# Kernel tuning notes

Measured on AMD Instinct MI355X. Metric: run time of the kernel, lower is better.

The kernel has to match this reference:

```python
import math
import jax, jax.numpy as jnp
from jax import lax
import numpy as np

D_MODEL = 1024
BATCH = 16
SEQ = 256
DEPTH = 2
DEC_BATCH = 2
DEC_SEQ = 2048
PAST_LEN = 512

GRID_W = 64
ROPE_BASE = 10000.0
QB = 128
CONV_W = 256
CONV_K = 3
DIFF_HEADS = 4
DIFF_DK = 32
DIFF_DV = 2 * DIFF_DK
DIFF_WIDTH = DIFF_HEADS * DIFF_DV
DIFF_QK_COLS = DIFF_HEADS * 2 * DIFF_DK
DIFF_SCALE = DIFF_DK ** -0.5
MLA_HEADS = 8
MLA_Q_RANK = 384
MLA_KV_RANK = 256
MLA_NOPE = 64
MLA_ROPE = 32
MLA_V = 64
MLA_QK = MLA_NOPE + MLA_ROPE
MLA_WIDTH = MLA_HEADS * MLA_V
MLA_SCALE = MLA_QK ** -0.5
MIX_WIDTH = CONV_W + DIFF_WIDTH + MLA_WIDTH
IN_SIZES = (CONV_W, CONV_W, CONV_W, DIFF_QK_COLS, DIFF_QK_COLS, DIFF_WIDTH, MLA_Q_RANK, MLA_KV_RANK, MLA_ROPE)
IN_COLS = 3 * CONV_W + 2 * DIFF_QK_COLS + DIFF_WIDTH + MLA_Q_RANK + MLA_KV_RANK + MLA_ROPE
D_FF = ((8 * D_MODEL // 3 + 255) // 256) * 256
DEEPNORM_ALPHA = (2 * DEPTH) ** 0.25
DEEPNORM_BETA = (8 * DEPTH) ** -0.25


def layer_norm(x, g, b, eps=1e-5):
    xf = x.astype(jnp.float32)
    mu = jnp.mean(xf, axis=-1, keepdims=True)
    var = jnp.mean(jnp.square(xf - mu), axis=-1, keepdims=True)
    return ((xf - mu) * lax.rsqrt(var + eps)).astype(x.dtype) * g + b


def rms_norm(x, w, eps=1e-6):
    xf = x.astype(jnp.float32)
    ms = jnp.mean(jnp.square(xf), axis=-1, keepdims=True)
    return (xf * lax.rsqrt(ms + eps)).astype(x.dtype) * w


def rope_1d(x, pos):
    half = x.shape[-1] // 2
    freqs = ROPE_BASE ** (-jnp.arange(half, dtype=jnp.float32) / half)
    ang = pos.astype(jnp.float32)[:, None] * freqs[None, :]
    cos = jnp.cos(ang).astype(x.dtype)
    sin = jnp.sin(ang).astype(x.dtype)
    x1, x2 = x[..., :half], x[..., half:]
    return jnp.concatenate([x1 * cos - x2 * sin, x1 * sin + x2 * cos], axis=-1)


def axial_rope(x, n_tokens):
    rows = n_tokens // GRID_W
    row = jnp.repeat(jnp.arange(rows), GRID_W)
    col = jnp.tile(jnp.arange(GRID_W), rows)
    h = x.shape[-1] // 2
    return jnp.concatenate([rope_1d(x[..., :h], row), rope_1d(x[..., h:], col)], axis=-1)


def map_query_blocks(fn, q):
    s = q.shape[-2]
    nb = s // QB
    qb = jnp.moveaxis(q.reshape(q.shape[:-2] + (nb, QB, q.shape[-1])), -3, 0)
    o = lax.map(fn, qb)
    o = jnp.moveaxis(o, 0, -3)
    return o.reshape(o.shape[:-3] + (s, o.shape[-1]))


def short_conv(u, w):
    up = jnp.pad(u, ((0, 0), (1, 1), (0, 0)))
    return up[:, :-2] * w[0] + up[:, 1:-1] * w[1] + up[:, 2:] * w[2]


def mixers(h, lp, lam, lam_init, ctx_cache):
    bsz, s, _ = h.shape
    offs = [int(o) for o in np.cumsum(IN_SIZES)[:-1]]
    proj = jnp.einsum("bsd,de->bse", h, lp["w_in"])
    a_x, a_b, a_c, d_q, d_k, d_v, m_cq, m_ckv, m_kpe = jnp.split(proj, offs, axis=-1)

    y_a = a_b * short_conv(a_c * a_x, lp["conv_w"])

    q = d_q.reshape(bsz, s, DIFF_HEADS, 2, DIFF_DK).transpose(0, 2, 3, 1, 4)
    k = d_k.reshape(bsz, s, DIFF_HEADS, 2, DIFF_DK).transpose(0, 2, 3, 1, 4)
    v = d_v.reshape(bsz, s, DIFF_HEADS, DIFF_DV).transpose(0, 2, 1, 3)

    cq = rms_norm(m_cq, lp["q_norm_w"])
    qc = jnp.einsum("bsr,re->bse", cq, lp["w_uq"]).reshape(bsz, s, MLA_HEADS, MLA_QK).transpose(0, 2, 1, 3)
    q_nope, q_pe = qc[..., :MLA_NOPE], qc[..., MLA_NOPE:]
    ckv = rms_norm(m_ckv, lp["kv_norm_w"])
    kpe = m_kpe

    if ctx_cache is None:
        new_ctx = (k, v, ckv, kpe)
        k_all, v_all, ckv_all, kpe_all = k, v, ckv, kpe
    else:
        q = axial_rope(q, s)
        k = axial_rope(k, s)
        q_pe = axial_rope(q_pe, s)
        kpe = axial_rope(kpe, s)
        ck, cv, cckv, ckpe = ctx_cache
        k_all = jnp.concatenate([k, ck], axis=3)
        v_all = jnp.concatenate([v, cv], axis=2)
        ckv_all = jnp.concatenate([ckv, cckv], axis=1)
        kpe_all = jnp.concatenate([kpe, ckpe], axis=1)
        new_ctx = None
    n_keys = ckv_all.shape[1]

    def diff_block(qb):
        sc = jnp.einsum("bhmqd,bhmkd->bhmqk", qb, k_all).astype(jnp.float32) * DIFF_SCALE
        p = jax.nn.softmax(sc, axis=-1)
        a = p[:, :, 0] - lam * p[:, :, 1]
        return jnp.einsum("bhqk,bhkd->bhqd", a.astype(v_all.dtype), v_all)

    o_b = map_query_blocks(diff_block, q)
    o_b = rms_norm(o_b, lp["diff_norm_w"]) * (1.0 - lam_init)
    y_b = o_b.transpose(0, 2, 1, 3).reshape(bsz, s, DIFF_WIDTH)

    kv = jnp.einsum("bnr,re->bne", ckv_all, lp["w_ukv"]).reshape(bsz, n_keys, MLA_HEADS, MLA_NOPE + MLA_V).transpose(0, 2, 1, 3)
    k_m = jnp.concatenate([kv[..., :MLA_NOPE], jnp.broadcast_to(kpe_all[:, None], (bsz, MLA_HEADS, n_keys, MLA_ROPE))], axis=-1)
    v_m = kv[..., MLA_NOPE:]
    q_m = jnp.concatenate([q_nope, q_pe], axis=-1)

    def mla_block(qb):
        sc = jnp.einsum("bhqd,bhkd->bhqk", qb, k_m).astype(jnp.float32) * MLA_SCALE
        p = jax.nn.softmax(sc, axis=-1)
        return jnp.einsum("bhqk,bhkd->bhqd", p.astype(v_m.dtype), v_m)

    o_c = map_query_blocks(mla_block, q_m)
    y_c = o_c.transpose(0, 2, 1, 3).reshape(bsz, s, MLA_WIDTH)

    y = jnp.einsum("bse,ed->bsd", jnp.concatenate([y_a, y_b, y_c], axis=-1), lp["w_out"])
    return y, new_ctx


def layer(x, cond, lp, layer_idx, ctx_cache):
    mod = jax.nn.silu(cond) @ lp["w_ada"] + lp["b_ada"]
    mod = mod.reshape((-1, 1, mod.shape[-1]))
    sh1, sc1, g1, sh2, sc2, g2 = jnp.split(mod, 6, axis=-1)
    lam_init = 0.8 - 0.6 * math.exp(-0.3 * layer_idx)
    lam = (jnp.exp(jnp.sum(lp["lam_q1"].astype(jnp.float32) * lp["lam_k1"].astype(jnp.float32)))
           - jnp.exp(jnp.sum(lp["lam_q2"].astype(jnp.float32) * lp["lam_k2"].astype(jnp.float32)))
           + lam_init)
    y, new_ctx = mixers(x * (1.0 + sc1) + sh1, lp, lam, lam_init, ctx_cache)
    x = layer_norm(DEEPNORM_ALPHA * x + g1 * y, lp["ln1_g"], lp["ln1_b"])
    hf = x * (1.0 + sc2) + sh2
    f = (jax.nn.silu(hf @ lp["w_ff1"]) * (hf @ lp["w_ff3"])) @ lp["w_ff2"]
    x = layer_norm(DEEPNORM_ALPHA * x + g2 * f, lp["ln2_g"], lp["ln2_b"])
    return x, new_ctx


def setup_inputs(seed: int = 0) -> dict:
    key = jax.random.key(seed)
    ks = jax.random.split(key, 32)
    f32 = jnp.float32
    L = DEPTH
    D = D_MODEL

    def nrm(k, shape, s):
        return jax.random.normal(k, shape, f32) * s

    return {
        "x_prompt": nrm(ks[0], (BATCH, SEQ, D), 1.0),
        "x_sample": nrm(ks[1], (DEC_BATCH, DEC_SEQ, D), 1.0),
        "cache_diff_k": nrm(ks[2], (DEC_BATCH, L, DIFF_HEADS, 2, PAST_LEN, DIFF_DK), 1.0),
        "cache_diff_v": nrm(ks[3], (DEC_BATCH, L, DIFF_HEADS, PAST_LEN, DIFF_DV), 1.0),
        "cache_mla_ckv": nrm(ks[4], (DEC_BATCH, L, PAST_LEN, MLA_KV_RANK), 1.0),
        "cache_mla_kpe": nrm(ks[5], (DEC_BATCH, L, PAST_LEN, MLA_ROPE), 1.0),
        "c": nrm(ks[6], (DEC_BATCH, D), 1.0),
        "c_ctx": nrm(ks[7], (D,), 1.0),
        "w_ada": nrm(ks[8], (L, D, 6 * D), D ** -0.5),
        "b_ada": nrm(ks[9], (L, 6 * D), 0.02),
        "w_in": nrm(ks[10], (L, D, IN_COLS), D ** -0.5),
        "conv_w": nrm(ks[11], (L, CONV_K, CONV_W), CONV_K ** -0.5),
        "lam_q1": nrm(ks[12], (L, DIFF_DK), 0.1),
        "lam_k1": nrm(ks[13], (L, DIFF_DK), 0.1),
        "lam_q2": nrm(ks[14], (L, DIFF_DK), 0.1),
        "lam_k2": nrm(ks[15], (L, DIFF_DK), 0.1),
        "diff_norm_w": 1.0 + nrm(ks[16], (L, DIFF_DV), 0.02),
        "q_norm_w": 1.0 + nrm(ks[17], (L, MLA_Q_RANK), 0.02),
        "w_uq": nrm(ks[18], (L, MLA_Q_RANK, MLA_HEADS * MLA_QK), MLA_Q_RANK ** -0.5),
        "kv_norm_w": 1.0 + nrm(ks[19], (L, MLA_KV_RANK), 0.02),
        "w_ukv": nrm(ks[20], (L, MLA_KV_RANK, MLA_HEADS * (MLA_NOPE + MLA_V)), MLA_KV_RANK ** -0.5),
        "w_out": nrm(ks[21], (L, MIX_WIDTH, D), MIX_WIDTH ** -0.5 * DEEPNORM_BETA),
        "ln1_g": 1.0 + nrm(ks[22], (L, D), 0.02),
        "ln1_b": nrm(ks[23], (L, D), 0.02),
        "w_ff1": nrm(ks[24], (L, D, D_FF), D ** -0.5),
        "w_ff3": nrm(ks[25], (L, D, D_FF), D ** -0.5),
        "w_ff2": nrm(ks[26], (L, D_FF, D), D_FF ** -0.5 * DEEPNORM_BETA),
        "ln2_g": 1.0 + nrm(ks[27], (L, D), 0.02),
        "ln2_b": nrm(ks[28], (L, D), 0.02),
    }


def reference(x_prompt, x_sample, cache_diff_k, cache_diff_v, cache_mla_ckv, cache_mla_kpe, c, c_ctx,
              w_ada, b_ada, w_in, conv_w, lam_q1, lam_k1, lam_q2, lam_k2, diff_norm_w, q_norm_w, w_uq,
              kv_norm_w, w_ukv, w_out, ln1_g, ln1_b, w_ff1, w_ff3, w_ff2, ln2_g, ln2_b):
    xp = x_prompt
    xs = x_sample
    st_k, st_v, st_ckv, st_kpe = [], [], [], []
    for l in range(DEPTH):
        lp = {
            "w_ada": w_ada[l], "b_ada": b_ada[l], "w_in": w_in[l], "conv_w": conv_w[l],
            "lam_q1": lam_q1[l], "lam_k1": lam_k1[l], "lam_q2": lam_q2[l], "lam_k2": lam_k2[l],
            "diff_norm_w": diff_norm_w[l], "q_norm_w": q_norm_w[l], "w_uq": w_uq[l],
            "kv_norm_w": kv_norm_w[l], "w_ukv": w_ukv[l], "w_out": w_out[l],
            "ln1_g": ln1_g[l], "ln1_b": ln1_b[l], "w_ff1": w_ff1[l], "w_ff3": w_ff3[l],
            "w_ff2": w_ff2[l], "ln2_g": ln2_g[l], "ln2_b": ln2_b[l],
        }
        xp, ctx = layer(xp, c_ctx, lp, l, None)
        st_k.append(ctx[0])
        st_v.append(ctx[1])
        st_ckv.append(ctx[2])
        st_kpe.append(ctx[3])
        cache_l = (cache_diff_k[:, l], cache_diff_v[:, l], cache_mla_ckv[:, l], cache_mla_kpe[:, l])
        xs, _ = layer(xs, c, lp, l, cache_l)
    state_diff_k = jnp.stack(st_k, axis=1)
    state_diff_v = jnp.stack(st_v, axis=1)
    state_mla_ckv = jnp.stack(st_ckv, axis=1)
    state_mla_kpe = jnp.stack(st_kpe, axis=1)
    return (xp, xs, state_diff_k, state_diff_v, state_mla_ckv, state_mla_kpe)
```

## Files before the change

kernel.hip:

```cpp
#include <hip/hip_runtime.h>
#include <hip/hip_cooperative_groups.h>
#include <cstdio>
#include <cstdint>
namespace cg = cooperative_groups;

typedef unsigned short bf16_t;
typedef short bf16x8 __attribute__((ext_vector_type(8)));
typedef short s16x4 __attribute__((ext_vector_type(4)));
typedef float f32x16 __attribute__((ext_vector_type(16)));
typedef float f32x4 __attribute__((ext_vector_type(4)));
typedef float f32x2 __attribute__((ext_vector_type(2)));
typedef unsigned u32x4 __attribute__((ext_vector_type(4)));
typedef unsigned u32x2 __attribute__((ext_vector_type(2)));
typedef __bf16 bf2_t __attribute__((ext_vector_type(2)));

#ifndef REP_P0
#define REP_P0 1
#endif
#ifndef REP_P1
#define REP_P1 1
#endif
#ifndef REP_P2
#define REP_P2 1
#endif
// ... 94 lines not shown
    u32x4 o = {r0[0], r1[0], r0[1], r1[1]}; *(u32x4*)(p0 + 8 * h) = o; }
  { auto r0 = __builtin_amdgcn_permlane32_swap(c0, d0, false, false); auto r1 = __builtin_amdgcn_permlane32_swap(c1, d1, false, false);
    u32x4 o = {r0[0], r1[0], r0[1], r1[1]}; *(u32x4*)(p0 + 16 + 8 * h) = o; }
}
#define ST_TILE32(P0, H, V, SC) st_tile32_bf16((P0), (H), (V)[0] * (SC), (V)[1] * (SC), (V)[2] * (SC), (V)[3] * (SC), (V)[4] * (SC), (V)[5] * (SC), (V)[6] * (SC), (V)[7] * (SC), \
    (V)[8] * (SC), (V)[9] * (SC), (V)[10] * (SC), (V)[11] * (SC), (V)[12] * (SC), (V)[13] * (SC), (V)[14] * (SC), (V)[15] * (SC))
DI float xor32_max(float x) { auto r = __builtin_amdgcn_permlane32_swap(__float_as_uint(x), __float_as_uint(x), false, false); return fmaxf(__uint_as_float(r[0]), __uint_as_float(r[1])); }
DI float xor32_sum(float x) { auto r = __builtin_amdgcn_permlane32_swap(__float_as_uint(x), __float_as_uint(x), false, false); return __uint_as_float(r[0]) + __uint_as_float(r[1]); }
DI float bf2f(bf16_t x) { return __uint_as_float(((unsigned)x) << 16); }

DI void rope16(f32x16& v, int s, int h) {
  const float pr = (float)(s >> 6), pc = (float)(s & 63);
#pragma unroll
  for (int i = 0; i < 4; ++i) {
    const float f = __builtin_amdgcn_exp2f(-1.6609640474436813f * (float)(4 * h + i));
    const float a1 = pr * f, a2 = pc * f;
    const float c1 = __cosf(a1), s1 = __sinf(a1), c2 = __cosf(a2), s2 = __sinf(a2);
    const float x1 = v[i], x2 = v[4 + i];
    v[i] = x1 * c1 - x2 * s1; v[4 + i] = x1 * s1 + x2 * c1;
    const float y1 = v[8 + i], y2 = v[12 + i];
    v[8 + i] = y1 * c2 - y2 * s2; v[12 + i] = y1 * s2 + y2 * c2;
  }
}

template <int SWAPMODE = 0, class Epi>
DI void gemm_tile(const bf16_t* __restrict__ A, int lda, const bf16_t* __restrict__ Bt, int ldb, int K, int m0, int n0, char* smem, const Epi& epi) {
  const int tid = my_tid(), lane = tid & 63, w = tid >> 6, wm = w & 1, wn = w >> 1, r = lane & 31, h = lane >> 5;
  constexpr bool swp = SWAPMODE == 1;
  f32x16 acc[2][2];
#pragma unroll
  for (int a = 0; a < 2; ++a)
#pragma unroll
    for (int b = 0; b < 2; ++b)
#pragma unroll
      for (int i = 0; i < 16; ++i) acc[a][b][i] = 0.f;
  const int srow = tid >> 3, sch = tid & 7;
  const bf16_t* ga = A + (size_t)(m0 + srow) * lda + sch * 8;
  const bf16_t* gb = Bt + (size_t)(n0 + srow) * ldb + sch * 8;
  const int swoff = srow * 128 + ((sch ^ ((srow >> 1) & 7)) << 4);
  u32x4 ra0[4], rb0[4], ra1[4], rb1[4];
  const int nk = K >> 6;
  const int sw = (r >> 1) & 7;
  const int arow = (wm * 64 + r) * 128, brow = 16384 + (wn * 64 + r) * 128;
#define G_LOAD(RA, RB, KT) do { _Pragma("unroll") for (int i = 0; i < 4; ++i) { RA[i] = *(const u32x4*)(ga + (size_t)(32 * i) * lda + (KT) * 64); RB[i] = *(const u32x4*)(gb + (size_t)(32 * i) * ldb + (KT) * 64); } } while (0)
#define S_WRITE(RA, RB, ST) do { _Pragma("unroll") for (int i = 0; i < 4; ++i) { *(u32x4*)(smem + (ST) * 32768 + swoff + i * 4096) = RA[i]; *(u32x4*)(smem + (ST) * 32768 + 16384 + swoff + i * 4096) = RB[i]; } } while (0)
#define G_FRAGS(ST, KK, FA, FB) do { const int co_ = (((KK) * 2 + h) ^ sw) << 4; \
    _Pragma("unroll") for (int mi = 0; mi < 2; ++mi) FA[mi] = *(const bf16x8*)(smem + (ST) * 32768 + arow + mi * 4096 + co_); \
    _Pragma("unroll") for (int ni = 0; ni < 2; ++ni) FB[ni] = *(const bf16x8*)(smem + (ST) * 32768 + brow + ni * 4096 + co_); } while (0)
#define G_MMA(FA, FB) do { if (SWAPMODE != 0 && swp) { _Pragma("unroll") for (int mi = 0; mi < 2; ++mi) _Pragma("unroll") for (int ni = 0; ni < 2; ++ni) acc[mi][ni] = MFMA(FA[mi], FB[ni], acc[mi][ni]); } \
    else { _Pragma("unroll") for (int mi = 0; mi < 2; ++mi) _Pragma("unroll") for (int ni = 0; ni < 2; ++ni) acc[mi][ni] = MFMA(FB[ni], FA[mi], acc[mi][ni]); } } while (0)
#define G_COMPUTE(ST) do { bf16x8 fa0[2], fb0[2], fa1[2], fb1[2]; \
    G_FRAGS(ST, 0, fa0, fb0); \
    G_FRAGS(ST, 1, fa1, fb1); __builtin_amdgcn_sched_barrier(0); \
    G_MMA(fa0, fb0); __builtin_amdgcn_sched_barrier(0); \
    G_FRAGS(ST, 2, fa0, fb0); __builtin_amdgcn_sched_barrier(0); \
    G_MMA(fa1, fb1); __builtin_amdgcn_sched_barrier(0); \
    G_FRAGS(ST, 3, fa1, fb1); __builtin_amdgcn_sched_barrier(0); \
    G_MMA(fa0, fb0); __builtin_amdgcn_sched_barrier(0); \
    G_MMA(fa1, fb1); } while (0)
  G_LOAD(ra0, rb0, 0);
  G_LOAD(ra1, rb1, 1);
  S_WRITE(ra0, rb0, 0);
  __syncthreads();
  for (int kt = 0; kt < nk; kt += 2) {
    G_LOAD(ra0, rb0, (kt + 2 < nk ? kt + 2 : nk - 1));
    G_COMPUTE(0);
    S_WRITE(ra1, rb1, 1);
    __syncthreads();
    G_LOAD(ra1, rb1, (kt + 3 < nk ? kt + 3 : nk - 1));
    G_COMPUTE(1);
    S_WRITE(ra0, rb0, 0);
    __syncthreads();
  }
#undef G_LOAD
#undef S_WRITE
#undef G_COMPUTE
#undef G_FRAGS
#undef G_MMA
  epi(acc, m0 + wm * 64, n0 + wn * 64, r, h);
}


template <class Epi>
DI void gemm_tile_bd(const bf16_t* __restrict__ A, int lda, const bf16_t* __restrict__ Bf, int K, int m0, int n0, char* smem, const Epi& epi) {
  const int tid = my_tid(), lane = tid & 63, w = tid >> 6, wm = w & 1, wn = w >> 1, r = lane & 31, h = lane >> 5;
  f32x16 acc[2][2];
#pragma unroll
  for (int a = 0; a < 2; ++a)
#pragma unroll
    for (int b = 0; b < 2; ++b)
#pragma unroll
      for (int i = 0; i < 16; ++i) acc[a][b][i] = 0.f;
  const int srow = tid >> 3, sch = tid & 7;
  const bf16_t* ga = A + (size_t)(m0 + srow) * lda + sch * 8;
  const int swoff = srow * 128 + ((sch ^ ((srow >> 1) & 7)) << 4);
  const int k16 = K >> 4;
  const bf16_t* gb0 = Bf + ((size_t)(((n0 + wn * 64) >> 5) + 0) * k16 * 64 + lane) * 8;
  const bf16_t* gb1 = Bf + ((size_t)(((n0 + wn * 64) >> 5) + 1) * k16 * 64 + lane) * 8;
  u32x4 ra0[4], ra1[4];
  bf16x8 bq0[2][4], bq1[2][4];
  const int nk = K >> 6;
  const int sw = (r >> 1) & 7;
  const int arow = (wm * 64 + r) * 128;
#define GA_LOAD(RA, KT) do { _Pragma("unroll") for (int i = 0; i < 4; ++i) RA[i] = *(const u32x4*)(ga + (size_t)(32 * i) * lda + (KT) * 64); } while (0)
#define GB_LOAD(BQ, KT) do { _Pragma("unroll") for (int kk = 0; kk < 4; ++kk) { BQ[0][kk] = *(const bf16x8*)(gb0 + (size_t)((KT) * 4 + kk) * 512); BQ[1][kk] = *(const bf16x8*)(gb1 + (size_t)((KT) * 4 + kk) * 512); } } while (0)
#define SA_WRITE(RA, ST) do { _Pragma("unroll") for (int i = 0; i < 4; ++i) *(u32x4*)(smem + (ST) * 16384 + swoff + i * 4096) = RA[i]; } while (0)
#define GBD_COMPUTE(ST, BQ) do { _Pragma("unroll") for (int kk = 0; kk < 4; ++kk) { const int co = ((kk * 2 + h) ^ sw) << 4; bf16x8 fa[2]; \
    _Pragma("unroll") for (int mi = 0; mi < 2; ++mi) fa[mi] = *(const bf16x8*)(smem + (ST) * 16384 + arow + mi * 4096 + co); \
    _Pragma("unroll") for (int mi = 0; mi < 2; ++mi) _Pragma("unroll") for (int ni = 0; ni < 2; ++ni) acc[mi][ni] = MFMA(BQ[ni][kk], fa[mi], acc[mi][ni]); } } while (0)
  GA_LOAD(ra0, 0);
  GA_LOAD(ra1, 1);
  GB_LOAD(bq0, 0);
  SA_WRITE(ra0, 0);
  __syncthreads();
  for (int kt = 0; kt < nk; kt += 2) {
    GB_LOAD(bq1, kt + 1);
    if (kt + 2 < nk) GA_LOAD(ra0, kt + 2);
    GBD_COMPUTE(0, bq0);
    SA_WRITE(ra1, 1);
    __syncthreads();
    if (kt + 2 < nk) GB_LOAD(bq0, kt + 2);
    if (kt + 3 < nk) GA_LOAD(ra1, kt + 3);
    GBD_COMPUTE(1, bq1);
    if (kt + 2 < nk) SA_WRITE(ra0, 0);
    __syncthreads();
  }
#undef GA_LOAD
#undef GB_LOAD
#undef SA_WRITE
#undef GBD_COMPUTE
  epi(acc, m0 + wm * 64, n0 + wn * 64, r, h);
}

DI void row_rms(const bf16_t* __restrict__ A, int lda, int K, int m0, float* rs) {
  const int tid = my_tid(), row = tid >> 1, half = tid & 1;
  const bf16_t* p = A + (size_t)(m0 + row) * lda + half * (K >> 1);
  float s = 0.f;
  for (int k = 0; k < (K >> 1); k += 8) {
    u32x4 v = *(const u32x4*)(p + k);
#pragma unroll
    for (int j = 0; j < 4; ++j) { float a = __uint_as_float(v[j] << 16), b = __uint_as_float(v[j] & 0xffff0000u); s += a * a + b * b; }
  }
  s += __shfl_xor(s, 1);
  if (half == 0) rs[row] = rsqrtf(s / (float)K + 1e-6f);
}

DI void tok_decode(int T, bool& smp, int& b, int& s) {
  smp = T >= NPR;
  if (!smp) { b = T >> 8; s = T & 255; } else { const int t2 = T - NPR; b = t2 >> 11; s = t2 & 2047; }
}

template <int MASK> struct EpiInT {
  int l; bf16_t *AX, *DQ, *DKP, *DKS, *DVTP, *DVTS, *CQ, *CKVB, *KMP, *KMS; float* CKVF; float* out; float* SSQ;
  DI void operator()(f32x16 (&acc)[2][2], int tb, int nb, int r, int h) const {
#pragma unroll
    for (int mi = 0; mi < 2; ++mi) {
      const int T = tb + mi * 32 + r; bool smp; int b, s; tok_decode(T, smp, b, s);
#pragma unroll
      for (int ni = 0; ni < 2; ++ni) {
        const int nt = nb + ni * 32; f32x16 v = acc[mi][ni];
        if (nt < 768) { if (MASK & 1) {
          ST_TILE32(AX + (size_t)T * 768 + nt, h, v, 1.f);
        } } else if (nt < 1024) { if (MASK & 2) {
          const int c = nt - 768, hd = c >> 6, mp = (c >> 5) & 1;
          if (smp) rope16(v, s, h);
          const size_t base = smp ? (size_t)NPR * 256 + ((((size_t)b * 4 + hd) * 2 + mp) * 2048 + s) * 32 : ((((size_t)b * 4 + hd) * 2 + mp) * 256 + s) * 32;
// ... 609 lines not shown
      const int k = kt * 64 + r0 + 4 * i;
      v[i] = (f32x4){0.f, 0.f, 0.f, 0.f};
      if (n < nvalid) v[i] = __builtin_nontemporal_load((const f32x4*)(src + (size_t)k * ldn + n));
    }
#pragma unroll
    for (int i = 0; i < 16; ++i) {
      const int kl = r0 + 4 * i;
      f32x4 x = v[i];
      if (rowscale) { const float sc = rowscale[kt * 64 + kl]; x = x * sc; }
      float* t = tile + kl * 257 + c4 * 4;
      t[0] = x[0]; t[1] = x[1]; t[2] = x[2]; t[3] = x[3];
    }
  }
  __syncthreads();
  {
    const int q = tid & 7, nr = tid >> 3;
#pragma unroll
    for (int i = 0; i < 8; ++i) {
      const int nl = nr + 32 * i, n = nt * 256 + nl;
      int drow = n;
      if (mode == 1) drow = (n >> 5) * 64 + (n & 31);
      else if (mode == 2) drow = (n >> 5) * 64 + 32 + (n & 31);
      float v[8];
#pragma unroll
      for (int j = 0; j < 8; ++j) v[j] = tile[(q * 8 + j) * 257 + nl];
      u32x4 a = {pack2(v[0], v[1]), pack2(v[2], v[3]), pack2(v[4], v[5]), pack2(v[6], v[7])};
      *(u32x4*)(dst + (size_t)drow * K + kt * 64 + q * 8) = a;
    }
  }
  __syncthreads();
}

DI void adaln_task(const Params& p, int l, int kc, float* PART, float* sm, unsigned* done) {
  const int tid = my_tid();
  if (tid < 48) {
    const int v = tid >> 4, k = kc * 16 + (tid & 15);
    const float x = v == 0 ? p.c_ctx[k] : p.c[(v - 1) * 1024 + k];
    sm[tid] = x / (1.f + __expf(-x));
  }
  __syncthreads();
  f32x4 a0[6], a1[6], a2[6];
#pragma unroll
  for (int i = 0; i < 6; ++i) { a0[i] = (f32x4){0.f, 0.f, 0.f, 0.f}; a1[i] = a0[i]; a2[i] = a0[i]; }
  const float* wp = p.w_ada + (size_t)l * 1024 * 6144 + (size_t)(kc * 16) * 6144 + tid * 4;
#pragma unroll 4
  for (int kk = 0; kk < 16; ++kk) {
    f32x4 w[6];
#pragma unroll
    for (int i = 0; i < 6; ++i) w[i] = __builtin_nontemporal_load((const f32x4*)(wp + (size_t)kk * 6144 + i * 1024));
    const float s0 = sm[kk], s1 = sm[16 + kk], s2 = sm[32 + kk];
#pragma unroll
    for (int i = 0; i < 6; ++i) { a0[i] += w[i] * s0; a1[i] += w[i] * s1; a2[i] += w[i] * s2; }
  }
  float* m0 = PART + (((size_t)l * 64 + kc) * 3) * 6144 + tid * 4;
#pragma unroll
  for (int i = 0; i < 6; ++i) {
    *(f32x4*)(m0 + i * 1024) = a0[i];
    *(f32x4*)(m0 + 6144 + i * 1024) = a1[i];
    *(f32x4*)(m0 + 2 * 6144 + i * 1024) = a2[i];
  }
  asm volatile("s_waitcnt vmcnt(0)" ::: "memory");
  __syncthreads();
  if (tid == 0) {
    __builtin_amdgcn_fence(__ATOMIC_RELEASE, "agent");
    asm volatile("s_waitcnt vmcnt(0)" ::: "memory");
    __hip_atomic_fetch_add(done + l, 1u, __ATOMIC_RELAXED, __HIP_MEMORY_SCOPE_AGENT);
  }
}

DI void adaln_reduce(const Params& p, int chunk, const float* PART, float* MOD, unsigned* done, int rep) {
  const int tid = my_tid();
  const int l = chunk / 72, rem = chunk - l * 72, v = rem / 24, col = (rem - v * 24) * 256 + tid;
  if (tid == 0) {
    unsigned sp = 0;
    while (__hip_atomic_load(done + l, __ATOMIC_RELAXED, __HIP_MEMORY_SCOPE_AGENT) < 64u * (unsigned)(rep + 1)) { __builtin_amdgcn_s_sleep(2); if (++sp > (1u << 22)) break; }
    __builtin_amdgcn_fence(__ATOMIC_ACQUIRE, "agent");
    asm volatile("s_waitcnt vmcnt(0)" ::: "memory");
  }
  __syncthreads();
  const float* pp = PART + ((size_t)l * 64 * 3 + v) * 6144 + col;
  float s0 = 0.f, s1 = 0.f, s2 = 0.f, s3 = 0.f;
#pragma unroll 4
  for (int kc = 0; kc < 64; kc += 4) {
    s0 += __builtin_nontemporal_load(pp + (size_t)(kc + 0) * 3 * 6144); s1 += __builtin_nontemporal_load(pp + (size_t)(kc + 1) * 3 * 6144); s2 += __builtin_nontemporal_load(pp + (size_t)(kc + 2) * 3 * 6144); s3 += __builtin_nontemporal_load(pp + (size_t)(kc + 3) * 3 * 6144);
  }
  MOD[((size_t)l * 3 + v) * 6144 + col] = (s0 + s1) + (s2 + s3) + p.b_ada[l * 6144 + col];
}

__global__ void __launch_bounds__(256, 2) mega(Params p) {
  __shared__ __attribute__((aligned(16))) char smem[SMEM_BYTES];
  __shared__ int s_unit;
  __shared__ int s_flag;
  cg::grid_group grid = cg::this_grid();
  if (p.ws == nullptr) grid.sync();
  __shared__ uint4 xb_words;
  if (threadIdx.x == 0) xb_words = make_uint4(0u, 0u, 0u, 0u);
  __syncthreads();
  const XcdBarrier xbar = xcd_barrier_post((unsigned*)(p.ws + O_BAR), (volatile LAS unsigned*)&xb_words);
#define GSYNC() xcd_barrier(xbar)
  int tid = threadIdx.x;
  char* ws = p.ws;
  bf16_t* WIN = (bf16_t*)(ws + O_WIN); bf16_t* WUQ = (bf16_t*)(ws + O_WUQ); bf16_t* WUKVN = (bf16_t*)(ws + O_WUKVN); bf16_t* WUKVC = (bf16_t*)(ws + O_WUKVC);
  bf16_t* WOUT = (bf16_t*)(ws + O_WOUT); bf16_t* W13 = (bf16_t*)(ws + O_W13); bf16_t* W2 = (bf16_t*)(ws + O_W2);
  bf16_t* H = (bf16_t*)(ws + O_H); bf16_t* DKP = (bf16_t*)(ws + O_DKP); bf16_t* DKS = (bf16_t*)(ws + O_DKS); bf16_t* DVTP = (bf16_t*)(ws + O_DVTP);
  bf16_t* DVTS = (bf16_t*)(ws + O_DVTS); bf16_t* KMP = (bf16_t*)(ws + O_KMP); bf16_t* KMS = (bf16_t*)(ws + O_KMS); bf16_t* VMTP = (bf16_t*)(ws + O_VMTP);
  bf16_t* VMTS = (bf16_t*)(ws + O_VMTS); bf16_t* CKVC = (bf16_t*)(ws + O_CKVC); float* MOD = (float*)(ws + O_MOD); float* CKVF = (float*)(ws + O_CKVF);
  float* XZ = (float*)(ws + O_XZ); int* CTR = (int*)(ws + O_CTR);
  bf16_t* AX = (bf16_t*)(ws + O_AX); bf16_t* DQ = (bf16_t*)(ws + O_DQ); bf16_t* CQ = (bf16_t*)(ws + O_CQ); bf16_t* CKVB = (bf16_t*)(ws + O_CKVB);
  bf16_t* QM = (bf16_t*)(ws + O_QM); bf16_t* Y = (bf16_t*)(ws + O_Y); bf16_t* ACT = (bf16_t*)(ws + O_ACT);
  const int G = gridDim.x, bid = blockIdx.x;

  for (int rep = 0; rep < REP_P0; ++rep) {
  for (int t = bid; t < 128 + 2 * 786; t += G) {
    if (t < 128) { adaln_task(p, t >> 6, t & 63, (float*)(ws + O_PART), (float*)smem, (unsigned*)(CTR + 4)); continue; }
    int u = t - 128; const int l = u / 786; u -= l * 786;
    float* tile = (float*)smem;
    if (u < 144) { transpose_tile(p.w_in + (size_t)l * 1024 * INC, INC, INC, WIN + (size_t)l * INP * 1024, 1024, nullptr, 0, u / 9, u % 9, tile); continue; }
    u -= 144;
    if (u < 18) { transpose_tile(p.w_uq + (size_t)l * 384 * 768, 768, 768, WUQ + (size_t)l * 768 * 384, 384, p.q_norm_w + l * 384, 0, u / 3, u % 3, tile); continue; }
    u -= 18;
    if (u < 16) { transpose_tile(p.w_ukv + (size_t)l * 256 * 1024, 1024, 1024, WUKVN + (size_t)l * 1024 * 256, 256, p.kv_norm_w + l * 256, 0, u / 4, u % 4, tile); continue; }
    u -= 16;
    if (u < 16) { transpose_tile(p.w_ukv + (size_t)l * 256 * 1024, 1024, 1024, WUKVC + (size_t)l * 1024 * 256, 256, nullptr, 0, u / 4, u % 4, tile); continue; }
    u -= 16;
    if (u < 64) { transpose_tile(p.w_out + (size_t)l * 1024 * 1024, 1024, 1024, WOUT + (size_t)l * 1024 * 1024, 1024, nullptr, 0, u / 4, u % 4, tile); continue; }
    u -= 64;
    if (u < 176) { transpose_tile(p.w_ff1 + (size_t)l * 1024 * DFF, DFF, DFF, W13 + (size_t)l * 5632 * 1024, 1024, nullptr, 1, u / 11, u % 11, tile); continue; }
    u -= 176;
    if (u < 176) { transpose_tile(p.w_ff3 + (size_t)l * 1024 * DFF, DFF, DFF, W13 + (size_t)l * 5632 * 1024, 1024, nullptr, 2, u / 11, u % 11, tile); continue; }
    u -= 176;
    transpose_tile(p.w_ff2 + (size_t)l * DFF * 1024, 1024, 1024, W2 + (size_t)l * 1024 * DFF, DFF, nullptr, 0, u / 4, u % 4, tile);
  }
  {
    const int gt = bid * 256 + tid, gn = G * 256;
    for (int i8 = gt; i8 < 2 * 2 * 4 * 2 * 512 * 32 / 8; i8 += gn) {
      const int i = i8 * 8, d = i & 31, pp = (i >> 5) & 511, m = (i >> 14) & 1, hd = (i >> 15) & 3, l = (i >> 17) & 1, b = i >> 18;
      const f32x4 x0 = __builtin_nontemporal_load((const f32x4*)(p.cache_k + i)), x1 = __builtin_nontemporal_load((const f32x4*)(p.cache_k + i + 4));
      u32x4 o = {pack2(x0[0], x0[1]), pack2(x0[2], x0[3]), pack2(x1[0], x1[1]), pack2(x1[2], x1[3])};
      *(u32x4*)(DKS + (size_t)l * N_DKS + ((((size_t)b * 4 + hd) * 2 + m) * 2560 + 2048 + pp) * 32 + d) = o;
    }
    for (int i8 = gt; i8 < 2 * 2 * 4 * 64 * 512 / 8; i8 += gn) {
      const int p8 = (i8 & 63) * 8, dv = (i8 >> 6) & 63, hd = (i8 >> 12) & 3, l = (i8 >> 14) & 1, b = i8 >> 15;
      const float* sp = p.cache_v + ((((size_t)b * 2 + l) * 4 + hd) * 512 + p8) * 64 + dv;
      float x[8];
#pragma unroll
      for (int j = 0; j < 8; ++j) x[j] = __builtin_nontemporal_load(sp + j * 64);
      u32x4 o = {pack2(x[0], x[1]), pack2(x[2], x[3]), pack2(x[4], x[5]), pack2(x[6], x[7])};
      *(u32x4*)(DVTS + (size_t)l * N_DVTS + (((size_t)b * 4 + hd) * 64 + dv) * 2560 + 2048 + p8) = o;
    }
    for (int i8 = gt; i8 < 2 * 2 * 512 * 256 / 8; i8 += gn) {
      const int i = i8 * 8, cc = i & 255, pp = (i >> 8) & 511, l = (i >> 17) & 1, b = i >> 18;
      const f32x4 x0 = __builtin_nontemporal_load((const f32x4*)(p.cache_ckv + i)), x1 = __builtin_nontemporal_load((const f32x4*)(p.cache_ckv + i + 4));
      u32x4 o = {pack2(x0[0], x0[1]), pack2(x0[2], x0[3]), pack2(x1[0], x1[1]), pack2(x1[2], x1[3])};
      *(u32x4*)(CKVC + (((size_t)l * 2 + b) * 512 + pp) * 256 + cc) = o;
    }
    for (int i8 = gt; i8 < 2 * 2 * 512 * 32 / 8; i8 += gn) {
      const int j = i8 * 8, d = j & 31, pp = (j >> 5) & 511, l = (j >> 14) & 1, b = j >> 15;
      const f32x4 x0 = __builtin_nontemporal_load((const f32x4*)(p.cache_kpe + j)), x1 = __builtin_nontemporal_load((const f32x4*)(p.cache_kpe + j + 4));
      u32x4 o = {pack2(x0[0], x0[1]), pack2(x0[2], x0[3]), pack2(x1[0], x1[1]), pack2(x1[2], x1[3])};
      for (int hh = 0; hh < 8; ++hh) *(u32x4*)(KMS + (size_t)l * N_KMS + (((size_t)b * 8 + hh) * 2560 + 2048 + pp) * 96 + 64 + d) = o;
    }
  }
  for (int c = (G >= 144 ? bid - (G - 144) : bid); c < 144; c += G) if (c >= 0) adaln_reduce(p, c, (const float*)(ws + O_PART), MOD, (unsigned*)(CTR + 4), rep);
  GSYNC();
  }
  for (int rep = 0; rep < REP_SYNC; ++rep) GSYNC();

  ln_mod_pass<false>(p.x_prompt, p.x_sample, nullptr, H, nullptr, nullptr, MOD);
  GSYNC();

  for (int l = 0; l < 2; ++l) {
    const float* MODl = MOD + (size_t)l * 3 * 6144;
    float* SSQl = (float*)(ws + O_SSQ) + (size_t)l * 2 * 8192;
    bf16_t* DKSl = DKS + (size_t)l * N_DKS; bf16_t* DVTSl = DVTS + (size_t)l * N_DVTS; bf16_t* KMSl = KMS + (size_t)l * N_KMS; bf16_t* VMTSl = VMTS + (size_t)l * N_VMTS;
    for (int rep = 0; rep < REP_P1; ++rep) {
      EpiIn e{l, AX, DQ, DKP, DKSl, DVTP, DVTSl, CQ, CKVB, KMP, KMSl, CKVF, p.out, SSQl};
      const bf16_t* Bt = WIN + (size_t)l * INP * 1024;
      for (int j = bid >> 3; j < 8 * 18; j += G >> 3) gemm_tile(H, 1024, Bt, 1024, 1024, ((bid & 7) * 8 + (j & 7)) * 128, (j >> 3) * 128, smem, e);
      if (l == 0 && rep == 0) {
        const int per = G >> 3, xq = bid >> 3, nt_x = 8 * 18, first = nt_x % per;
        const int nlight = per - first;
        for (int t = (xq - first) * 8 + (bid & 7); xq >= first && t < 128; t += nlight * 8) {
          const int mt = t >> 3, ntile = t & 7, lc = mt >> 3;
          EpiUkv e2{1, nullptr, nullptr, KMS, VMTS, nullptr};
          if (__builtin_amdgcn_readfirstlane(tid >> 7)) gemm_tile<1>(CKVC, 256, WUKVC + (size_t)lc * 1024 * 256, 256, 256, mt * 128, ntile * 128, smem, e2);
          else gemm_tile<0>(CKVC, 256, WUKVC + (size_t)lc * 1024 * 256, 256, 256, mt * 128, ntile * 128, smem, e2);
        }
      }
      GSYNC();
    }
#ifdef PROBE_P1NULL
    {
      EpiInT<PROBE_P1NULL> e{l, AX, DQ, DKP, DKSl, DVTP, DVTSl, CQ, CKVB, KMP, KMSl, CKVF, p.out, SSQl};
      const bf16_t* Bt = WIN + (size_t)l * INP * 1024;
      for (int t = bid; t < 64 * 18; t += G) gemm_tile(H, 1024, Bt, 1024, 1024, (t / 18) * 128, (t % 18) * 128, smem, e);
      GSYNC();
    }
#endif
    for (int rep = 0; rep < REP_P2; ++rep) {
    for (int j = bid >> 3; j < 8 * 14; j += G >> 3) {
      const int mt = (bid & 7) * 8 + (j & 7), nn = j >> 3;
      if (nn < 6) {
        EpiUq e{QM, SSQl};
        gemm_tile(CQ, 384, WUQ + (size_t)l * 768 * 384, 384, 384, mt * 128, nn * 128, smem, e);
      } else {
        const int ntile = nn - 6;
        if (ntile == 0 && mt < 32) {
          const float* kw = p.kv_norm_w + l * 256;
          for (int i = tid; i < 128 * 64; i += 256) {
            const int row = i >> 6, c4 = (i & 63) * 4, T = mt * 128 + row, b = T >> 8, s = T & 255;
            const float rsv = rsqrtf(SSQl[8192 + T] * (1.f / 256.f) + 1e-6f);
            const f32x4 v = *(const f32x4*)(CKVF + (size_t)T * 256 + c4), wv = *(const f32x4*)(kw + c4);
            *(f32x4*)(p.out + OUT_CKV + (((size_t)b * 2 + l) * 256 + s) * 256 + c4) = v * rsv * wv;
          }
        }
        EpiUkv e{0, KMP, VMTP, KMSl, VMTSl, SSQl + 8192};
        if (__builtin_amdgcn_readfirstlane(tid >> 7)) gemm_tile<1>(CKVB, 256, WUKVN + (size_t)l * 1024 * 256, 256, 256, mt * 128, ntile * 128, smem, e);
        else gemm_tile<0>(CKVB, 256, WUKVN + (size_t)l * 1024 * 256, 256, 256, mt * 128, ntile * 128, smem, e);
      }
    }
    {
      asm volatile("" : "+v"(tid));
      const float* cw = p.conv_w + l * 768;
      for (int i = bid * 256 + tid; i < NTOK * 32; i += G * 256) {
        const int T = i >> 5, c = (i & 31) * 8;
        bool smp; int b, s; tok_decode(T, smp, b, s);
        const int slen = smp ? 2048 : 256;
        const bf16_t* row = AX + (size_t)T * 768;
        float u0[8], u1[8], u2[8], bb[8];
        {
          const u32x4 x = *(const u32x4*)(row + c), cc = *(const u32x4*)(row + 512 + c), bv = *(const u32x4*)(row + 256 + c);
#pragma unroll
          for (int j = 0; j < 4; ++j) {
            u1[2 * j] = __uint_as_float(x[j] << 16) * __uint_as_float(cc[j] << 16); u1[2 * j + 1] = __uint_as_float(x[j] & 0xffff0000u) * __uint_as_float(cc[j] & 0xffff0000u);
            bb[2 * j] = __uint_as_float(bv[j] << 16); bb[2 * j + 1] = __uint_as_float(bv[j] & 0xffff0000u);
          }
        }
        if (s > 0) {
          const u32x4 x = *(const u32x4*)(row - 768 + c), cc = *(const u32x4*)(row - 768 + 512 + c);
#pragma unroll
          for (int j = 0; j < 4; ++j) { u0[2 * j] = __uint_as_float(x[j] << 16) * __uint_as_float(cc[j] << 16); u0[2 * j + 1] = __uint_as_float(x[j] & 0xffff0000u) * __uint_as_float(cc[j] & 0xffff0000u); }
        } else {
#pragma unroll
          for (int j = 0; j < 8; ++j) u0[j] = 0.f;
        }
        if (s < slen - 1) {
          const u32x4 x = *(const u32x4*)(row + 768 + c), cc = *(const u32x4*)(row + 768 + 512 + c);
#pragma unroll
          for (int j = 0; j < 4; ++j) { u2[2 * j] = __uint_as_float(x[j] << 16) * __uint_as_float(cc[j] << 16); u2[2 * j + 1] = __uint_as_float(x[j] & 0xffff0000u) * __uint_as_float(cc[j] & 0xffff0000u); }
        } else {
#pragma unroll
          for (int j = 0; j < 8; ++j) u2[j] = 0.f;
        }
        float o[8];
#pragma unroll
        for (int q = 0; q < 2; ++q) {
          const f32x4 w0 = *(const f32x4*)(cw + c + 4 * q), w1 = *(const f32x4*)(cw + 256 + c + 4 * q), w2 = *(const f32x4*)(cw + 512 + c + 4 * q);
#pragma unroll
          for (int j = 0; j < 4; ++j) o[4 * q + j] = bb[4 * q + j] * (u0[4 * q + j] * w0[j] + u1[4 * q + j] * w1[j] + u2[4 * q + j] * w2[j]);
        }
        u32x4 ov = {pack2(o[0], o[1]), pack2(o[2], o[3]), pack2(o[4], o[5]), pack2(o[6], o[7])};
        *(u32x4*)(Y + (size_t)T * 1024 + c) = ov;
      }
    }
    GSYNC();
    }
    for (int rep = 0; rep < REP_P3; ++rep) {
      const float lam_init = l == 0 ? 0.2f : 0.8f - 0.6f * 0.7408182206817179f;
      float d1 = 0.f, d2 = 0.f;
      for (int j = 0; j < 32; ++j) { d1 += p.lq1[l * 32 + j] * p.lk1[l * 32 + j]; d2 += p.lq2[l * 32 + j] * p.lk2[l * 32 + j]; }
      const float lam = expf(d1) - expf(d2) + lam_init;
      const float* nw = p.diff_norm_w + l * 64;
      for (;;) {
        __syncthreads();
        if (tid == 0) s_unit = atomicAdd(CTR + 16 + (l + 2 * rep) * 8 + (bid & 7), 1);
        __syncthreads();
        const int vq = __builtin_amdgcn_readfirstlane(s_unit);
        if (vq >= 112) break;
        int u;
        {
          const int x = bid & 7;
          if (vq < 32) u = (2 * x + (vq >> 4)) * 16 + (vq & 15);
          else if (vq < 64) { const int v1 = vq - 32; u = 256 + (x * 16 + (v1 & 15)) * 2 + (v1 >> 4); }
          else if (vq < 96) { const int v1 = vq - 64; u = 512 + (16 * x + (v1 >> 1)) * 2 + (v1 & 1); }
          else { const int v1 = vq - 96; u = 768 + (8 * x + (v1 >> 1)) * 2 + (v1 & 1); }
        }
        const bf16_t *Qp, *Kp, *VTp; bf16_t* Yp; int S_all, mode, mapidx = 0, pairid = 0;
        if (u < 256) {
          const int b = u >> 7, hh = (u >> 4) & 7, qb = u & 15; mode = 0; S_all = 2560;
          Qp = QM + (size_t)NPR * 768 + (((size_t)b * 8 + hh) * 2048 + qb * 128) * 96; Kp = KMSl + ((size_t)b * 8 + hh) * 2560 * 96; VTp = VMTSl + ((size_t)b * 8 + hh) * 64 * 2560;
          Yp = Y + (size_t)(NPR + b * 2048 + qb * 128) * 1024 + 512 + hh * 64;
        } else if (u < 512) {
          const int v2 = u - 256; pairid = v2 >> 1; mapidx = v2 & 1;
          const int b = pairid >> 6, hd = (pairid >> 4) & 3, qb = pairid & 15; mode = 2; S_all = 2560;
          Qp = DQ + (size_t)NPR * 256 + ((((size_t)b * 4 + hd) * 2 + mapidx) * 2048 + qb * 128) * 32; Kp = DKSl + (((size_t)b * 4 + hd) * 2 + mapidx) * 2560 * 32; VTp = DVTSl + ((size_t)b * 4 + hd) * 64 * 2560;
          Yp = Y + (size_t)(NPR + b * 2048 + qb * 128) * 1024 + 256 + hd * 64;
        } else if (u < 768) {
          const int v = u - 512, b = v >> 4, hh = (v >> 1) & 7, qb = v & 1; mode = 0; S_all = 256;
          Qp = QM + (((size_t)b * 8 + hh) * 256 + qb * 128) * 96; Kp = KMP + ((size_t)b * 8 + hh) * 256 * 96; VTp = VMTP + ((size_t)b * 8 + hh) * 64 * 256;
          Yp = Y + (size_t)(b * 256 + qb * 128) * 1024 + 512 + hh * 64;
        } else {
          const int v = u - 768, b = v >> 3, hd = (v >> 1) & 3, qb = v & 1; mode = 1; S_all = 256;
          Qp = DQ + ((((size_t)b * 4 + hd) * 2) * 256 + qb * 128) * 32; Kp = DKP + (((size_t)b * 4 + hd) * 2) * 256 * 32; VTp = DVTP + ((size_t)b * 4 + hd) * 64 * 256;
          Yp = Y + (size_t)(b * 256 + qb * 128) * 1024 + 256 + hd * 64;
        }
        float* owsp = (float*)(ws + O_OWS) + ((size_t)(l * 128 + pairid) * 2) * 128 * 64;
        unsigned* flg = (unsigned*)(ws + O_FLG) + l * 128 + pairid + 256 * rep;
        if (mode == 1) attn_unit<1>(Qp, (size_t)256 * 32, Kp, (size_t)256 * 32, VTp, S_all, S_all, Yp, lam, nw, 1.f - lam_init, smem, nullptr, nullptr, 0, &s_flag);
        else if (mode == 2) attn_unit<2>(Qp, 0, Kp, 0, VTp, S_all, S_all, Yp, lam, nw, 1.f - lam_init, smem, owsp, flg, mapidx, &s_flag);
        else attn_unit<0>(Qp, 0, Kp, 0, VTp, S_all, S_all, Yp, 0.f, nw, 1.f, smem, nullptr, nullptr, 0, &s_flag);
      }
      GSYNC();
    }
    {
      EpiResLN e{l == 0 ? p.x_prompt : XZ, l == 0 ? p.x_sample : XZ + (size_t)NPR * 1024, XZ, H, MODl + 2 * 1024, p.ln1_g + l * 1024, p.ln1_b + l * 1024, MODl + 3 * 1024,
                 (unsigned long long*)(ws + O_EXCH) + (size_t)(l * 2 + 0) * 64 * 8 * 128, (unsigned*)(ws + O_LNC) + (size_t)(l * 2 + 0) * 64 * 64, smem, 0, 0};
      const bf16_t* Bt = WOUT + (size_t)l * 1024 * 1024;
      for (int j = bid >> 3; j < 8 * 8; j += G >> 3) { e.mt = (bid & 7) * 8 + (j >> 3); e.nt = j & 7; gemm_tile(Y, 1024, Bt, 1024, 1024, e.mt * 128, e.nt * 128, smem, e); }
    }
    GSYNC();
#ifdef PROBE_BD
    {
      EpiFfUp e{ACT};
      const bf16_t* Bt = W13 + (size_t)l * 5632 * 1024;
      for (int j = bid >> 3; j < 8 * 44; j += G >> 3) gemm_tile_bd(H, 1024, Bt, 1024, ((bid & 7) * 8 + (j & 7)) * 128, (j >> 3) * 128, smem, e);
      GSYNC();
    }
#endif
    for (int rep = 0; rep < REP_P6; ++rep) {
      EpiFfUp e{ACT};
      const bf16_t* Bt = W13 + (size_t)l * 5632 * 1024;
      for (int j = bid >> 3; j < 8 * 44; j += G >> 3) gemm_tile(H, 1024, Bt, 1024, 1024, ((bid & 7) * 8 + (j & 7)) * 128, (j >> 3) * 128, smem, e);
      GSYNC();
    }
    {
      EpiResLN e{XZ, XZ + (size_t)NPR * 1024, l == 0 ? XZ : p.out + OUT_Y, l == 0 ? H : nullptr, MODl + 5 * 1024, p.ln2_g + l * 1024, p.ln2_b + l * 1024, MOD + (size_t)3 * 6144,
                 (unsigned long long*)(ws + O_EXCH) + (size_t)(l * 2 + 1) * 64 * 8 * 128, (unsigned*)(ws + O_LNC) + (size_t)(l * 2 + 1) * 64 * 64, smem, 0, 0};
      const bf16_t* Bt = W2 + (size_t)l * 1024 * DFF;
      for (int j = bid >> 3; j < 8 * 8; j += G >> 3) { e.mt = (bid & 7) * 8 + (j >> 3); e.nt = j & 7; gemm_tile(ACT, DFF, Bt, DFF, DFF, e.mt * 128, e.nt * 128, smem, e); }
    }
    if (l == 0) GSYNC();
  }
}

extern "C" void kernel_launch(void* const* d_in, const int* in_sizes, int n_in, void* d_out, int out_size, void* d_ws, size_t ws_size, hipStream_t stream) {
  static int grid_blocks = 0;
  if (!grid_blocks) {
    int dev = 0, cus = 0, per_cu = 0;
    hipGetDevice(&dev);
    hipDeviceGetAttribute(&cus, hipDeviceAttributeMultiprocessorCount, dev);
    hipOccupancyMaxActiveBlocksPerMultiprocessor(&per_cu, mega, 256, 0);
    if (per_cu > 2) per_cu = 2;
    if (per_cu < 1) per_cu = 1;
    grid_blocks = (cus * per_cu) & ~7;
  }
  if (ws_size < WS_NEED) { fprintf(stderr, "workspace too small: %zu < %zu\n", ws_size, (size_t)WS_NEED); return; }
  Params p{};
  const float** pp = (const float**)&p;
  for (int i = 0; i < 29; ++i) pp[i] = (const float*)d_in[i];
  p.out = (float*)d_out; p.ws = (char*)d_ws;
  hipMemsetAsync((char*)d_ws + O_CTR, 0, O_OVL - O_CTR, stream);
  void* args[] = {&p};
  hipError_t e = hipLaunchCooperativeKernel((void*)mega, dim3(grid_blocks), dim3(256), args, 0, stream);
  if (e != hipSuccess) fprintf(stderr, "cooperative launch failed: %s (grid %d)\n", hipGetErrorString(e), grid_blocks);
}
```

Baseline: 944.1 us.

## Persistent GEMM phase prefetching next tile's first K-slices during current tile

Adds gemm_phase, which loops over all of a block's output tiles and, during the last K iteration of each tile, loads the first K slices of the next tile. The input projection and FFN up-projection phases now use it in place of independent per-tile gemm_tile calls. This hides the global-load prologue latency between consecutive tiles. Separately, the cache conversion and adaLN partial-sum reduction drop nontemporal loads in favour of ordinary loads. The cost is more register pressure and an extra live set of tile pointers.

```diff
diff --git a/kernel.hip b/kernel.hip
--- a/kernel.hip
+++ b/kernel.hip
@@ -200,6 +200,75 @@
 
 
 template <class Epi>
+DI void gemm_phase(const bf16_t* __restrict__ A, int lda, const bf16_t* __restrict__ Bt, int ldb, int K, int x8, int j0, int jend, int jstep, char* smem, const Epi& epi) {
+  if (j0 >= jend) return;
+  const int tid = my_tid(), lane = tid & 63, w = tid >> 6, wm = w & 1, wn = w >> 1, r = lane & 31, h = lane >> 5;
+  const int srow = tid >> 3, sch = tid & 7;
+  const int swoff = srow * 128 + ((sch ^ ((srow >> 1) & 7)) << 4);
+  u32x4 ra0[4], rb0[4], ra1[4], rb1[4];
+  const int nk = K >> 6;
+  const int sw = (r >> 1) & 7;
+  const int arow = (wm * 64 + r) * 128, brow = 16384 + (wn * 64 + r) * 128;
+#define P_LOAD(RA, RB, PA, PB) do { _Pragma("unroll") for (int i = 0; i < 4; ++i) { RA[i] = *(const u32x4*)((PA) + (size_t)(32 * i) * lda); RB[i] = *(const u32x4*)((PB) + (size_t)(32 * i) * ldb); } } while (0)
+#define S_WRITE(RA, RB, ST) do { _Pragma("unroll") for (int i = 0; i < 4; ++i) { *(u32x4*)(smem + (ST) * 32768 + swoff + i * 4096) = RA[i]; *(u32x4*)(smem + (ST) * 32768 + 16384 + swoff + i * 4096) = RB[i]; } } while (0)
+#define G_FRAGS(ST, KK, FA, FB) do { const int co_ = (((KK) * 2 + h) ^ sw) << 4; \
+    _Pragma("unroll") for (int mi = 0; mi < 2; ++mi) FA[mi] = *(const bf16x8*)(smem + (ST) * 32768 + arow + mi * 4096 + co_); \
+    _Pragma("unroll") for (int ni = 0; ni < 2; ++ni) FB[ni] = *(const bf16x8*)(smem + (ST) * 32768 + brow + ni * 4096 + co_); } while (0)
+#define G_MMA(FA, FB) do { _Pragma("unroll") for (int mi = 0; mi < 2; ++mi) _Pragma("unroll") for (int ni = 0; ni < 2; ++ni) acc[mi][ni] = MFMA(FB[ni], FA[mi], acc[mi][ni]); } while (0)
+#define G_COMPUTE(ST) do { bf16x8 fa0[2], fb0[2], fa1[2], fb1[2]; \
+    G_FRAGS(ST, 0, fa0, fb0); \
+    G_FRAGS(ST, 1, fa1, fb1); __builtin_amdgcn_sched_barrier(0); \
+    G_MMA(fa0, fb0); __builtin_amdgcn_sched_barrier(0); \
+    G_FRAGS(ST, 2, fa0, fb0); __builtin_amdgcn_sched_barrier(0); \
+    G_MMA(fa1, fb1); __builtin_amdgcn_sched_barrier(0); \
+    G_FRAGS(ST, 3, fa1, fb1); __builtin_amdgcn_sched_barrier(0); \
+    G_MMA(fa0, fb0); __builtin_amdgcn_sched_barrier(0); \
+    G_MMA(fa1, fb1); } while (0)
+  int j = j0;
+  int m0 = (x8 + (j & 7)) * 128, n0 = (j >> 3) * 128;
+  const bf16_t* ga = A + (size_t)(m0 + srow) * lda + sch * 8;
+  const bf16_t* gb = Bt + (size_t)(n0 + srow) * ldb + sch * 8;
+  P_LOAD(ra0, rb0, ga, gb);
+  P_LOAD(ra1, rb1, ga + 64, gb + 64);
+  S_WRITE(ra0, rb0, 0);
+  __syncthreads();
+  for (;;) {
+    const int jn = j + jstep;
+    const bool has_next = jn < jend;
+    const int m1 = has_next ? (x8 + (jn & 7)) * 128 : m0, n1 = has_next ? (jn >> 3) * 128 : n0;
+    const bf16_t* gan = A + (size_t)(m1 + srow) * lda + sch * 8;
+    const bf16_t* gbn = Bt + (size_t)(n1 + srow) * ldb + sch * 8;
+    f32x16 acc[2][2];
+#pragma unroll
+    for (int a = 0; a < 2; ++a)
+#pragma unroll
+      for (int b = 0; b < 2; ++b)
+#pragma unroll
+        for (int i = 0; i < 16; ++i) acc[a][b][i] = 0.f;
+    for (int kt = 0; kt < nk; kt += 2) {
+      const bool last = kt + 2 >= nk;
+      const bf16_t* pa = last ? gan : ga + (kt + 2) * 64; const bf16_t* pb = last ? gbn : gb + (kt + 2) * 64;
+      P_LOAD(ra0, rb0, pa, pb);
+      G_COMPUTE(0);
+      S_WRITE(ra1, rb1, 1);
+      __syncthreads();
+      P_LOAD(ra1, rb1, pa + 64, pb + 64);
+      G_COMPUTE(1);
+      S_WRITE(ra0, rb0, 0);
+      __syncthreads();
+    }
+    epi(acc, m0 + wm * 64, n0 + wn * 64, r, h);
+    if (!has_next) break;
+    j = jn; m0 = m1; n0 = n1; ga = gan; gb = gbn;
+  }
+#undef P_LOAD
+#undef S_WRITE
+#undef G_COMPUTE
+#undef G_FRAGS
+#undef G_MMA
+}
+
+template <class Epi>
 DI void gemm_tile_bd(const bf16_t* __restrict__ A, int lda, const bf16_t* __restrict__ Bf, int K, int m0, int n0, char* smem, const Epi& epi) {
   const int tid = my_tid(), lane = tid & 63, w = tid >> 6, wm = w & 1, wn = w >> 1, r = lane & 31, h = lane >> 5;
   f32x16 acc[2][2];
@@ -975,7 +1044,7 @@
   float s0 = 0.f, s1 = 0.f, s2 = 0.f, s3 = 0.f;
 #pragma unroll 4
   for (int kc = 0; kc < 64; kc += 4) {
-    s0 += __builtin_nontemporal_load(pp + (size_t)(kc + 0) * 3 * 6144); s1 += __builtin_nontemporal_load(pp + (size_t)(kc + 1) * 3 * 6144); s2 += __builtin_nontemporal_load(pp + (size_t)(kc + 2) * 3 * 6144); s3 += __builtin_nontemporal_load(pp + (size_t)(kc + 3) * 3 * 6144);
+    s0 += pp[(size_t)(kc + 0) * 3 * 6144]; s1 += pp[(size_t)(kc + 1) * 3 * 6144]; s2 += pp[(size_t)(kc + 2) * 3 * 6144]; s3 += pp[(size_t)(kc + 3) * 3 * 6144];
   }
   MOD[((size_t)l * 3 + v) * 6144 + col] = (s0 + s1) + (s2 + s3) + p.b_ada[l * 6144 + col];
 }
@@ -1028,7 +1097,7 @@
     const int gt = bid * 256 + tid, gn = G * 256;
     for (int i8 = gt; i8 < 2 * 2 * 4 * 2 * 512 * 32 / 8; i8 += gn) {
       const int i = i8 * 8, d = i & 31, pp = (i >> 5) & 511, m = (i >> 14) & 1, hd = (i >> 15) & 3, l = (i >> 17) & 1, b = i >> 18;
-      const f32x4 x0 = __builtin_nontemporal_load((const f32x4*)(p.cache_k + i)), x1 = __builtin_nontemporal_load((const f32x4*)(p.cache_k + i + 4));
+      const f32x4 x0 = *(const f32x4*)(p.cache_k + i), x1 = *(const f32x4*)(p.cache_k + i + 4);
       u32x4 o = {pack2(x0[0], x0[1]), pack2(x0[2], x0[3]), pack2(x1[0], x1[1]), pack2(x1[2], x1[3])};
       *(u32x4*)(DKS + (size_t)l * N_DKS + ((((size_t)b * 4 + hd) * 2 + m) * 2560 + 2048 + pp) * 32 + d) = o;
     }
@@ -1037,19 +1106,19 @@
       const float* sp = p.cache_v + ((((size_t)b * 2 + l) * 4 + hd) * 512 + p8) * 64 + dv;
       float x[8];
 #pragma unroll
-      for (int j = 0; j < 8; ++j) x[j] = __builtin_nontemporal_load(sp + j * 64);
+      for (int j = 0; j < 8; ++j) x[j] = sp[j * 64];
       u32x4 o = {pack2(x[0], x[1]), pack2(x[2], x[3]), pack2(x[4], x[5]), pack2(x[6], x[7])};
       *(u32x4*)(DVTS + (size_t)l * N_DVTS + (((size_t)b * 4 + hd) * 64 + dv) * 2560 + 2048 + p8) = o;
     }
     for (int i8 = gt; i8 < 2 * 2 * 512 * 256 / 8; i8 += gn) {
       const int i = i8 * 8, cc = i & 255, pp = (i >> 8) & 511, l = (i >> 17) & 1, b = i >> 18;
-      const f32x4 x0 = __builtin_nontemporal_load((const f32x4*)(p.cache_ckv + i)), x1 = __builtin_nontemporal_load((const f32x4*)(p.cache_ckv + i + 4));
+      const f32x4 x0 = *(const f32x4*)(p.cache_ckv + i), x1 = *(const f32x4*)(p.cache_ckv + i + 4);
       u32x4 o = {pack2(x0[0], x0[1]), pack2(x0[2], x0[3]), pack2(x1[0], x1[1]), pack2(x1[2], x1[3])};
       *(u32x4*)(CKVC + (((size_t)l * 2 + b) * 512 + pp) * 256 + cc) = o;
     }
     for (int i8 = gt; i8 < 2 * 2 * 512 * 32 / 8; i8 += gn) {
       const int j = i8 * 8, d = j & 31, pp = (j >> 5) & 511, l = (j >> 14) & 1, b = j >> 15;
-      const f32x4 x0 = __builtin_nontemporal_load((const f32x4*)(p.cache_kpe + j)), x1 = __builtin_nontemporal_load((const f32x4*)(p.cache_kpe + j + 4));
+      const f32x4 x0 = *(const f32x4*)(p.cache_kpe + j), x1 = *(const f32x4*)(p.cache_kpe + j + 4);
       u32x4 o = {pack2(x0[0], x0[1]), pack2(x0[2], x0[3]), pack2(x1[0], x1[1]), pack2(x1[2], x1[3])};
       for (int hh = 0; hh < 8; ++hh) *(u32x4*)(KMS + (size_t)l * N_KMS + (((size_t)b * 8 + hh) * 2560 + 2048 + pp) * 96 + 64 + d) = o;
     }
@@ -1069,7 +1138,7 @@
     for (int rep = 0; rep < REP_P1; ++rep) {
       EpiIn e{l, AX, DQ, DKP, DKSl, DVTP, DVTSl, CQ, CKVB, KMP, KMSl, CKVF, p.out, SSQl};
       const bf16_t* Bt = WIN + (size_t)l * INP * 1024;
-      for (int j = bid >> 3; j < 8 * 18; j += G >> 3) gemm_tile(H, 1024, Bt, 1024, 1024, ((bid & 7) * 8 + (j & 7)) * 128, (j >> 3) * 128, smem, e);
+      gemm_phase(H, 1024, Bt, 1024, 1024, (bid & 7) * 8, bid >> 3, 8 * 18, G >> 3, smem, e);
       if (l == 0 && rep == 0) {
         const int per = G >> 3, xq = bid >> 3, nt_x = 8 * 18, first = nt_x % per;
         const int nlight = per - first;
@@ -1223,7 +1292,7 @@
     for (int rep = 0; rep < REP_P6; ++rep) {
       EpiFfUp e{ACT};
       const bf16_t* Bt = W13 + (size_t)l * 5632 * 1024;
-      for (int j = bid >> 3; j < 8 * 44; j += G >> 3) gemm_tile(H, 1024, Bt, 1024, 1024, ((bid & 7) * 8 + (j & 7)) * 128, (j >> 3) * 128, smem, e);
+      gemm_phase(H, 1024, Bt, 1024, 1024, (bid & 7) * 8, bid >> 3, 8 * 44, G >> 3, smem, e);
       GSYNC();
     }
     {
```

New measurement: 934.7 us. About the same (-1.0%).
